# Kernel tuning notes

Measured on AMD Instinct MI355X. Metric: run time of the kernel, lower is better.

The kernel has to match this reference:

```python
"""Hybrid streaming-encoder block (Hymba-style parallel head groups).

Each layer: sandwich RMSNorm around one mixer sub-layer. A single combined input
projection feeds two head groups that read the same normalised input:
  group A: stick-breaking attention (8 heads x 64, strictly causal, no positions)
  group B: mLSTM matrix memory (4 heads x 128, chunkwise-parallel, stabilised)
Each group has a SiLU gate path of its own width (Mamba-style widening); the
gated group outputs are concatenated and sent through one output projection,
post-normed and added to the residual. Then a per-layer input embedding p[i]
is projected to D_MODEL, gated by sigmoid(residual) and added.

Inputs:  x (BATCH, SEQ, D_MODEL), p (DEPTH, BATCH, SEQ, 256), per-layer weights.
Output:  (BATCH, SEQ, D_MODEL).
"""
import jax, jax.numpy as jnp
from jax import lax

D_MODEL = 1024
BATCH = 8
SEQ = 4096
DEPTH = 1

CHUNK = 64
SB_BLOCK = 128
PLE_DIM = 256
MIX_WIDTH = D_MODEL
SB_WIDTH = MIX_WIDTH // 2
ML_WIDTH = MIX_WIDTH - SB_WIDTH
SB_HEADS = 8
ML_HEADS = 4
CONV_K = 4
EPS = 1e-6
SPLIT_SIZES = (SB_WIDTH, SB_WIDTH, SB_WIDTH, SB_WIDTH, ML_WIDTH, ML_WIDTH, ML_WIDTH, ML_WIDTH, ML_WIDTH, ML_HEADS, ML_HEADS)
N_IN = 4 * SB_WIDTH + 5 * ML_WIDTH + 2 * ML_HEADS


def _rmsnorm(x, w):
    xf = x.astype(jnp.float32)
    y = xf * lax.rsqrt(jnp.mean(xf * xf, axis=-1, keepdims=True) + EPS)
    return (y * w.astype(jnp.float32)).astype(x.dtype)


def _head_rmsnorm(y, w, n_heads):
    b, s, width = y.shape
    yf = y.astype(jnp.float32).reshape(b, s, n_heads, width // n_heads)
    yf = yf * lax.rsqrt(jnp.mean(yf * yf, axis=-1, keepdims=True) + EPS)
    return (yf.reshape(b, s, width) * w.astype(jnp.float32)).astype(y.dtype)


def _split_cols(u):
    bounds = []
    acc = 0
    for size in SPLIT_SIZES[:-1]:
        acc += size
        bounds.append(acc)
    return jnp.split(u, bounds, axis=-1)


def _split_heads(u, n_heads):
    b, s, width = u.shape
    return u.reshape(b, s, n_heads, width // n_heads).transpose(0, 2, 1, 3)


def _merge_heads(u):
    b, h, s, d = u.shape
    return u.transpose(0, 2, 1, 3).reshape(b, s, h * d)


def _causal_conv(u, w, bias):
    s = u.shape[1]
    k = w.shape[0]
    up = jnp.pad(u, ((0, 0), (k - 1, 0), (0, 0)))
    out = bias
    for j in range(k):
        out = out + w[j] * up[:, j:j + s]
    return out


def _stick_breaking_attention(q, k, v):
    s = q.shape[2]
    d = q.shape[3]
    scale = d ** -0.5
    outs = []
    for blk in range(s // SB_BLOCK):
        q0 = blk * SB_BLOCK
        k_end = q0 + SB_BLOCK
        qb = q[:, :, q0:k_end]
        kb = k[:, :, :k_end]
        vb = v[:, :, :k_end]
        z = jnp.einsum('bhqd,bhkd->bhqk', qb, kb).astype(jnp.float32) * scale
        t_pos = q0 + jnp.arange(SB_BLOCK)[:, None]
        s_pos = jnp.arange(k_end)[None, :]
        strict = s_pos < t_pos
        log_beta = jax.nn.log_sigmoid(z)
        log_keep = jnp.where(strict, log_beta - z, 0.0)
        after = lax.cumsum(log_keep, axis=3, reverse=True) - log_keep
        a = jnp.where(strict, jnp.exp(log_beta + after), 0.0)
        outs.append(jnp.einsum('bhqk,bhkd->bhqd', a, vb.astype(jnp.float32)))
    return jnp.concatenate(outs, axis=2).astype(q.dtype)


def _mlstm_chunkwise(q, k, v, i_pre, f_pre):
    out_dtype = q.dtype
    f32 = jnp.float32
    bsz, nh, s, d = q.shape
    nc = s // CHUNK

    def chunks(t):
        return t.astype(f32).reshape(bsz, nh, nc, CHUNK, d)

    q = chunks(q)
    k = chunks(k) * (d ** -0.5)
    v = chunks(v)
    ig = i_pre.astype(f32).transpose(0, 2, 1).reshape(bsz, nh, nc, CHUNK)
    lf = jax.nn.log_sigmoid(f_pre.astype(f32)).transpose(0, 2, 1).reshape(bsz, nh, nc, CHUNK)
    b = jnp.cumsum(lf, axis=-1)
    b_last = b[..., -1]

    g = b_last[..., None] - b + ig
    m_loc = jnp.max(g, axis=-1)
    w_loc = jnp.exp(g - m_loc[..., None])
    c_loc = jnp.einsum('bhcs,bhcsv,bhcsd->bhcvd', w_loc, v, k)
    n_loc = jnp.einsum('bhcs,bhcsd->bhcd', w_loc, k)

    def step(carry, xs):
        c_st, n_st, m_st = carry
        bl, ml, cl, nl = xs
        m_new = jnp.maximum(bl + m_st, ml)
        a = jnp.exp(bl + m_st - m_new)
        gg = jnp.exp(ml - m_new)
        c_new = a[..., None, None] * c_st + gg[..., None, None] * cl
        n_new = a[..., None] * n_st + gg[..., None] * nl
        return (c_new, n_new, m_new), (c_st, n_st, m_st)

    init = (jnp.zeros((bsz, nh, d, d), f32), jnp.zeros((bsz, nh, d), f32), jnp.zeros((bsz, nh), f32))
    xs = (jnp.moveaxis(b_last, 2, 0), jnp.moveaxis(m_loc, 2, 0), jnp.moveaxis(c_loc, 2, 0), jnp.moveaxis(n_loc, 2, 0))
    _, (c_prev, n_prev, m_prev) = lax.scan(step, init, xs)
    c_prev = jnp.moveaxis(c_prev, 0, 2)
    n_prev = jnp.moveaxis(n_prev, 0, 2)
    m_prev = jnp.moveaxis(m_prev, 0, 2)

    causal = jnp.tril(jnp.ones((CHUNK, CHUNK), dtype=bool))
    d_log = jnp.where(causal, b[..., :, None] - b[..., None, :] + ig[..., None, :], -jnp.inf)
    m_t = jnp.maximum(b + m_prev[..., None], jnp.max(d_log, axis=-1))
    w_intra = jnp.exp(d_log - m_t[..., None])
    scores = jnp.einsum('bhcld,bhcsd->bhcls', q, k) * w_intra
    carry_scale = jnp.exp(b + m_prev[..., None] - m_t)
    num = jnp.einsum('bhcls,bhcsv->bhclv', scores, v) + carry_scale[..., None] * jnp.einsum('bhcld,bhcvd->bhclv', q, c_prev)
    den = jnp.sum(scores, axis=-1) + carry_scale * jnp.einsum('bhcld,bhcd->bhcl', q, n_prev)
    h = num / jnp.maximum(jnp.abs(den), jnp.exp(-m_t))[..., None]
    return h.reshape(bsz, nh, s, d).astype(out_dtype)


def setup_inputs(seed: int = 0) -> dict:
    key = jax.random.key(seed)
    ks = jax.random.split(key, 15)
    nrm = jax.random.normal
    f32 = jnp.float32
    return {
        'x': nrm(ks[0], (BATCH, SEQ, D_MODEL), f32),
        'p': nrm(ks[1], (DEPTH, BATCH, SEQ, PLE_DIM), f32),
        'pre_norm_w': 1.0 + 0.05 * nrm(ks[2], (DEPTH, D_MODEL), f32),
        'w_in': nrm(ks[3], (DEPTH, D_MODEL, N_IN), f32) * D_MODEL ** -0.5,
        'ml_conv_w': nrm(ks[4], (DEPTH, CONV_K, 2 * ML_WIDTH), f32) * CONV_K ** -0.5,
        'ml_conv_b': 0.02 * nrm(ks[5], (DEPTH, 2 * ML_WIDTH), f32),
        'ml_i_bias': 0.1 * nrm(ks[6], (DEPTH, ML_HEADS), f32),
        'ml_f_bias': jnp.linspace(3.0, 6.0, ML_HEADS, dtype=f32)[None, :] + 0.01 * nrm(ks[7], (DEPTH, ML_HEADS), f32),
        'sb_norm_w': 1.0 + 0.05 * nrm(ks[8], (DEPTH, SB_WIDTH), f32),
        'ml_norm_w': 1.0 + 0.05 * nrm(ks[9], (DEPTH, ML_WIDTH), f32),
        'w_out': nrm(ks[10], (DEPTH, MIX_WIDTH, D_MODEL), f32) * MIX_WIDTH ** -0.5,
        'post_norm_w': 1.0 + 0.05 * nrm(ks[11], (DEPTH, D_MODEL), f32),
        'ple_w_up': nrm(ks[12], (DEPTH, PLE_DIM, D_MODEL), f32) * PLE_DIM ** -0.5,
        'ple_w_gate': nrm(ks[13], (DEPTH, D_MODEL, D_MODEL), f32) * D_MODEL ** -0.5,
        'ple_b_gate': 0.02 * nrm(ks[14], (DEPTH, D_MODEL), f32),
    }


def reference(x, p, pre_norm_w, w_in, ml_conv_w, ml_conv_b, ml_i_bias, ml_f_bias, sb_norm_w, ml_norm_w, w_out, post_norm_w, ple_w_up, ple_w_gate, ple_b_gate):
    h = x
    for i in range(DEPTH):
        u = _rmsnorm(h, pre_norm_w[i])
        proj = u @ w_in[i]
        sb_q, sb_k, sb_v, sb_z, ml_q, ml_k, ml_v, ml_o, ml_z, ml_i, ml_f = _split_cols(proj)

        y_sb = _stick_breaking_attention(_split_heads(sb_q, SB_HEADS), _split_heads(sb_k, SB_HEADS), _split_heads(sb_v, SB_HEADS))
        y_sb = _head_rmsnorm(_merge_heads(y_sb), sb_norm_w[i], SB_HEADS) * jax.nn.silu(sb_z)

        qk = jax.nn.silu(_causal_conv(jnp.concatenate([ml_q, ml_k], axis=-1), ml_conv_w[i], ml_conv_b[i]))
        ml_q, ml_k = jnp.split(qk, 2, axis=-1)
        y_ml = _mlstm_chunkwise(_split_heads(ml_q, ML_HEADS), _split_heads(ml_k, ML_HEADS), _split_heads(ml_v, ML_HEADS), ml_i + ml_i_bias[i], ml_f + ml_f_bias[i])
        y_ml = jax.nn.sigmoid(ml_o) * _merge_heads(y_ml)
        y_ml = _head_rmsnorm(y_ml, ml_norm_w[i], ML_HEADS) * jax.nn.silu(ml_z)

        y = jnp.concatenate([y_sb, y_ml], axis=-1) @ w_out[i]
        h = h + _rmsnorm(y, post_norm_w[i])

        gate = jax.nn.sigmoid(h @ ple_w_gate[i] + ple_b_gate[i])
        h = h + gate * (p[i] @ ple_w_up[i])
    return h
```

## Files before the change

### kernel.hip

```cpp
#include <hip/hip_runtime.h>
#include <hip/hip_cooperative_groups.h>
#include <cstdio>
#include <cstdint>
namespace cg = cooperative_groups;
namespace pg8 {
#define PG8_LAS __attribute__((address_space(3)))
typedef unsigned short bf16_t;
typedef short bf16x8 __attribute__((ext_vector_type(8)));
typedef float f32x4 __attribute__((ext_vector_type(4)));
typedef unsigned u32x4 __attribute__((ext_vector_type(4)));
constexpr int BM = 256, BK = 64, HALF = 128, HTB = HALF * BK * 2  , STAGE_BYTES = 8 * HTB, NXCD = 8, WGM = 8;

__host__ __device__ __forceinline__ int lds_byte(int r, int c) { const int st = (r >> 4) * 2 + (c >> 5), rr = r & 15, cc = c & 31, ob = rr * 64 + cc * 2; return st * 1024 + (ob ^ (((ob >> 9) & 1) << 5)); }
__host__ __device__ __forceinline__ void stage_rc(int b, int& R, int& C) { const int st = b / 1024, sb = b % 1024, swz = sb ^ (((sb >> 9) & 1) << 5); R = (st >> 1) * 16 + swz / 64; C = (st & 1) * 32 + (swz % 64) / 2; }
__host__ __device__ __forceinline__ int perm32(int rho) { const int n = rho >> 4, i = rho & 15; return 8 * (i >> 2) + 4 * n + (i & 3); }

struct Unit { int pm, pn; };
struct Gemm { const bf16_t* A; const bf16_t* Bt; int M, N, K; };

struct StaticOrder {
    int nM, nN, nwg, G, c;
    __host__ __device__ void init(int M, int N, int G_, int c_) { nM = M / BM; nN = N / BM; nwg = nM * nN; G = G_; c = c_; }
    __host__ __device__ bool next(int i, Unit& u) const {
        const long L = (long)i * G + c; if (L >= nwg) return false;
        int wgid = (int)L; { const int q = nwg / NXCD, r = nwg % NXCD, xcd = wgid % NXCD, off = wgid / NXCD; wgid = (xcd < r ? xcd * (q + 1) : r * (q + 1) + (xcd - r) * q) + off; }
        const int nig = WGM * nN, gid = wgid / nig, fm = gid * WGM, gsz = (nM - fm) < WGM ? (nM - fm) : WGM;
        u.pm = fm + ((wgid % nig) % gsz); u.pn = (wgid % nig) / gsz; return true;
    }
    __device__ __forceinline__ void a_ready(const Unit&) const {}
    __device__ __forceinline__ void done(const Unit&) const {}
};

__device__ __forceinline__ unsigned cvt_pk_bf16(float lo, float hi) { unsigned r; asm volatile("v_cvt_pk_bf16_f32 %0, %1, %2" : "=v"(r) : "v"(lo), "v"(hi)); return r; }
typedef float f32x2 __attribute__((ext_vector_type(2)));
__device__ __forceinline__ f32x2 gelu_pk(f32x2 v) {
    const f32x2 av = __builtin_elementwise_abs(v), d = av * 0.2316418882f + 1.0f;
    f32x2 t; t.x = __builtin_amdgcn_rcpf(d.x); t.y = __builtin_amdgcn_rcpf(d.y);
    f32x2 q = t * 0.5307027145f + (-0.7265760135f); q = q * t + 0.7107068705f; q = q * t + (-0.142248368f); q = q * t + 0.127414796f; q = q * t;
    const f32x2 s = (v * v) * (-0.72134752044f);
    f32x2 e; e.x = __builtin_amdgcn_exp2f(s.x); e.y = __builtin_amdgcn_exp2f(s.y);
    const f32x2 m = v * (q * e), r = v - m;
    f32x2 o; o.x = v.x < 0.f ? m.x : r.x; o.y = v.y < 0.f ? m.y : r.y; return o;
}

template <int ACT  > struct EpiBf16 {
    static constexpr bool PERM = true, AFTER_DRAIN = false; static_assert(ACT == 0 || ACT == 1, "EpiBf16: ACT is 0 (none) or 1 (gelu_pk)");
    bf16_t* O; int ldc; const float* bias; int split_cols; size_t split_stride; float scale0;
    __device__ __forceinline__ void operator()(const f32x4 (&acc)[2][2][4][2], const Unit& u, int wr, int wc, int fr, int fq) const {
        const int row0 = u.pm * BM + wr * 64 + fr; int colt = u.pn * BM; bf16_t* base = O;
        float sc = 1.f; if (split_cols) { const int t = colt / split_cols; base += (size_t)t * split_stride; colt -= t * split_cols; if (t == 0) sc = scale0; }
        const int col0 = colt + wc * 32 + 8 * fq, bcol0 = u.pn * BM + wc * 32 + 8 * fq;
        f32x4 bv[2][2];
#pragma unroll
        for (int bj = 0; bj < 2; ++bj)
#pragma unroll
            for (int n = 0; n < 2; ++n) bv[bj][n] = bias ? *(const f32x4*)(bias + bcol0 + bj * HALF + 4 * n) : (f32x4){0.f, 0.f, 0.f, 0.f};
#pragma unroll
// ... 171 lines not shown
    for (int j = 0; j < 4; ++j) { const int n = (lane >> 3) + 8 * j; const LAS float* s = scr + (8 * c) * 33 + n;
        v4u o; o.x = pk2(s[0 * 33], s[1 * 33]); o.y = pk2(s[2 * 33], s[3 * 33]); o.z = pk2(s[4 * 33], s[5 * 33]); o.w = pk2(s[6 * 33], s[7 * 33]);
        *(v4u*)(WT + (size_t)(n0 + n) * K + k0 + 8 * c) = o; }
    LDS_WAIT(); asm volatile("" ::: "memory");
}

struct EpiGate {
    static constexpr bool PERM = true, AFTER_DRAIN = false;
    float* out; const bf16* pu; const float* bias;
    __device__ __forceinline__ void operator()(const pg8::f32x4 (&acc)[2][2][4][2], const pg8::Unit& u, int wr, int wc, int fr, int fq) const {
        const int row0 = u.pm * 256 + wr * 64 + fr, col0 = u.pn * 256 + wc * 32 + 8 * fq;
#pragma unroll
        for (int ai = 0; ai < 2; ++ai)
#pragma unroll
            for (int m = 0; m < 4; ++m) { const size_t ro = (size_t)(row0 + ai * 128 + m * 16) * DM;
#pragma unroll
                for (int bj = 0; bj < 2; ++bj) { const int c = col0 + bj * 128;
                    const f32x4 b0 = *(const f32x4*)(bias + c), b1 = *(const f32x4*)(bias + c + 4);
                    const f32x4 h0 = *(const f32x4*)(out + ro + c), h1 = *(const f32x4*)(out + ro + c + 4);
                    const v4u pw = *(const v4u*)(pu + ro + c);
                    const f32x4 v0 = acc[ai][bj][m][0] + b0, v1 = acc[ai][bj][m][1] + b1;
                    f32x4 o0, o1;
                    o0[0] = h0[0] + sigmoidf_(v0[0]) * bflo(pw.x); o0[1] = h0[1] + sigmoidf_(v0[1]) * bfhi(pw.x);
                    o0[2] = h0[2] + sigmoidf_(v0[2]) * bflo(pw.y); o0[3] = h0[3] + sigmoidf_(v0[3]) * bfhi(pw.y);
                    o1[0] = h1[0] + sigmoidf_(v1[0]) * bflo(pw.z); o1[1] = h1[1] + sigmoidf_(v1[1]) * bfhi(pw.z);
                    o1[2] = h1[2] + sigmoidf_(v1[2]) * bflo(pw.w); o1[3] = h1[3] + sigmoidf_(v1[3]) * bfhi(pw.w);
                    *(f32x4*)(out + ro + c) = o0; *(f32x4*)(out + ro + c + 4) = o1; } }
    }
};

struct Args { const float* in[15]; float* out; unsigned char* ws; };
struct Ctx {
    LAS unsigned char* lds; int tid, lane, wave, gw, NGW;
    const float *x, *p, *pre_w, *w_in, *conv_w, *conv_b, *i_bias, *f_bias, *sb_w, *ml_w, *w_out, *post_w, *w_up, *w_gate, *b_gate;
    float* out; bf16 *WT_IN, *WT_OUT, *WT_GATE, *WT_UP, *U, *Y, *HB, *PROJ, *Y2, *PU, *PB, *QKC; float* GATES;
};

__device__ __forceinline__ void phase0(Ctx& F) {
    {
        LAS float* scr = (LAS float*)(F.lds + F.wave * 16384);
        constexpr int I_IN = 16 * 144, I_O = 16 * 32, I_G = 16 * 32, I_U = 4 * 32, NIT = I_IN + I_O + I_G + I_U;
        for (int it = F.gw; it < NIT; it += F.NGW) {
            int r = it;
            if (r < I_IN) { p0_transpose_item(F.w_in, DM, NIN, 144, F.WT_IN, scr, r, F.lane); continue; } r -= I_IN;
            if (r < I_O) { p0_transpose_item(F.w_out, DM, DM, 32, F.WT_OUT, scr, r, F.lane); continue; } r -= I_O;
            if (r < I_G) { p0_transpose_item(F.w_gate, DM, DM, 32, F.WT_GATE, scr, r, F.lane); continue; } r -= I_G;
            p0_transpose_item(F.w_up, PLE, DM, 32, F.WT_UP, scr, r, F.lane);
        }
    }
    __syncthreads();
    LAS float* Wg = (LAS float*)F.lds;
    for (int e = F.tid; e < 1024 * 8; e += 512) Wg[e] = F.w_in[(size_t)(e >> 3) * NIN + NPROJ + (e & 7)];
    __syncthreads();
    for (int m = F.gw; m < MTOK; m += F.NGW) {
        const f32x4* xr = (const f32x4*)(F.x + (size_t)m * DM) + F.lane;
        f32x4 v[4]; float s = 0.f;
#pragma unroll
        for (int j = 0; j < 4; ++j) { v[j] = xr[64 * j]; s += (v[j].x * v[j].x + v[j].y * v[j].y) + (v[j].z * v[j].z + v[j].w * v[j].w); }
        const float rstd = 1.0f / sqrtf(wave_sum(s) * (1.f / DM) + EPS);
        float g[8];
#pragma unroll
        for (int i = 0; i < 8; ++i) g[i] = 0.f;
        unsigned long long* o8 = (unsigned long long*)(F.U + (size_t)m * DM) + F.lane;
#pragma unroll
        for (int j = 0; j < 4; ++j) {
            const f32x4 w = *((const f32x4*)F.pre_w + F.lane + 64 * j);
            const f32x4 u = v[j] * rstd * w;
            o8[64 * j] = (unsigned long long)pk2(u.x, u.y) | ((unsigned long long)pk2(u.z, u.w) << 32);
#pragma unroll
            for (int e = 0; e < 4; ++e) { const LAS f32x4* wg = (const LAS f32x4*)(Wg + (256 * j + 4 * F.lane + e) * 8); const f32x4 a = wg[0], b = wg[1]; const float ue = u[e];
                g[0] += ue * a.x; g[1] += ue * a.y; g[2] += ue * a.z; g[3] += ue * a.w; g[4] += ue * b.x; g[5] += ue * b.y; g[6] += ue * b.z; g[7] += ue * b.w; }
        }
#pragma unroll
        for (int i = 0; i < 8; ++i) g[i] = wave_sum(g[i]);
        if (F.lane == 0) {
            f32x4 gi, gf;
#pragma unroll
            for (int i = 0; i < 4; ++i) { gi[i] = g[i] + F.i_bias[i]; const float fp = g[4 + i] + F.f_bias[i];
                gf[i] = fp >= 0.f ? -log1pf(expf(-fp)) : fp - log1pf(expf(fp)); }
            *(f32x4*)(F.GATES + (size_t)m * 8) = gi; *(f32x4*)(F.GATES + (size_t)m * 8 + 4) = gf;
        }
    }
    for (size_t e = (size_t)(blockIdx.x * 512 + F.tid) * 8; e < (size_t)MTOK * PLE; e += (size_t)gridDim.x * 512 * 8) {
        const f32x4 a = *(const f32x4*)(F.p + e), b = *(const f32x4*)(F.p + e + 4);
        v4u o; o.x = pk2(a.x, a.y); o.y = pk2(a.z, a.w); o.z = pk2(b.x, b.y); o.w = pk2(b.z, b.w);
        *(v4u*)(F.PB + e) = o;
    }
}

__device__ __forceinline__ void phase_conv(Ctx& F) {
    const size_t NITEM = (size_t)MTOK * 128;
    for (size_t it = (size_t)blockIdx.x * 512 + F.tid; it < NITEM; it += (size_t)gridDim.x * 512) {
        const int row = (int)(it >> 7), c0 = (int)(it & 127) * 8, t = row & (SEQ - 1);
        float acc[8];
#pragma unroll
        for (int e = 0; e < 8; ++e) acc[e] = F.conv_b[c0 + e];
#pragma unroll
        for (int j = 0; j < 4; ++j) {
            if (t - 3 + j < 0) continue;
            const v4u r = *(const v4u*)(F.PROJ + (size_t)(row - 3 + j) * NPROJ + C_MLQ + c0);
            const f32x4 w0 = *(const f32x4*)(F.conv_w + j * 1024 + c0), w1 = *(const f32x4*)(F.conv_w + j * 1024 + c0 + 4);
            acc[0] += w0.x * bflo(r.x); acc[1] += w0.y * bfhi(r.x); acc[2] += w0.z * bflo(r.y); acc[3] += w0.w * bfhi(r.y);
            acc[4] += w1.x * bflo(r.z); acc[5] += w1.y * bfhi(r.z); acc[6] += w1.z * bflo(r.w); acc[7] += w1.w * bfhi(r.w);
        }
        const float sc = c0 >= 512 ? 0.08838834764831845f : 1.0f;
#pragma unroll
        for (int e = 0; e < 8; ++e) acc[e] = siluf_(acc[e]) * sc;
        v4u o; o.x = pk2(acc[0], acc[1]); o.y = pk2(acc[2], acc[3]); o.z = pk2(acc[4], acc[5]); o.w = pk2(acc[6], acc[7]);
        *(v4u*)(F.QKC + (size_t)row * 1024 + c0) = o;
    }
}

__device__ __forceinline__ void phase_norm(Ctx& F) {
    for (int m = F.gw; m < MTOK; m += F.NGW) {
        const v4u* yr = (const v4u*)(F.Y2 + (size_t)m * DM) + F.lane;
        float y[16]; float s = 0.f;
#pragma unroll
        for (int j = 0; j < 2; ++j) { const v4u r = yr[64 * j];
            y[8 * j + 0] = bflo(r.x); y[8 * j + 1] = bfhi(r.x); y[8 * j + 2] = bflo(r.y); y[8 * j + 3] = bfhi(r.y);
            y[8 * j + 4] = bflo(r.z); y[8 * j + 5] = bfhi(r.z); y[8 * j + 6] = bflo(r.w); y[8 * j + 7] = bfhi(r.w); }
#pragma unroll
        for (int e = 0; e < 16; ++e) s += y[e] * y[e];
        const float rstd = 1.0f / sqrtf(wave_sum(s) * (1.f / DM) + EPS);
#pragma unroll
        for (int j = 0; j < 2; ++j) {
            const int c = 512 * j + 8 * F.lane; const size_t o = (size_t)m * DM + c;
            const f32x4 x0 = *(const f32x4*)(F.x + o), x1 = *(const f32x4*)(F.x + o + 4);
            const f32x4 w0 = *(const f32x4*)(F.post_w + c), w1 = *(const f32x4*)(F.post_w + c + 4);
            f32x4 h0, h1;
#pragma unroll
            for (int e = 0; e < 4; ++e) { h0[e] = x0[e] + y[8 * j + e] * rstd * w0[e]; h1[e] = x1[e] + y[8 * j + 4 + e] * rstd * w1[e]; }
            *(f32x4*)(F.out + o) = h0; *(f32x4*)(F.out + o + 4) = h1;
            v4u hb; hb.x = pk2(h0[0], h0[1]); hb.y = pk2(h0[2], h0[3]); hb.z = pk2(h1[0], h1[1]); hb.w = pk2(h1[2], h1[3]);
            *(v4u*)(F.HB + o) = hb;
        }
    }
}
#define XB_TMO      128
#define XB_XCNT(j)  (256  + 64 * (j))
#define XB_XSUB(j)  (1280 + 64 * (j))
#define XB_XGEN(j)  (2304 + 64 * (j))
#define XB_TOP      3328
#define XB_TOPGEN   3392
#define XCD_BAR_WORDS 3456
#define XB_SPIN_CAP (1u << 18)

__device__ __forceinline__ unsigned xb_ld(unsigned* p)              { return __hip_atomic_load(p, __ATOMIC_RELAXED, __HIP_MEMORY_SCOPE_AGENT); }
__device__ __forceinline__ unsigned xb_add(unsigned* p, unsigned v) { return __hip_atomic_fetch_add(p, v, __ATOMIC_RELAXED, __HIP_MEMORY_SCOPE_AGENT); }
__device__ __forceinline__ unsigned xb_xcc_id() { return (unsigned)__builtin_amdgcn_s_getreg((3 << 11) | 20) & 0xFu; }
#define XB_SPIN(cond, bar) do { unsigned _sp = 0; while (cond) { __builtin_amdgcn_s_sleep(1); \
    if ((++_sp & 255u) == 0u) { if (xb_ld(&(bar)[XB_TMO])) break; if (_sp > XB_SPIN_CAP) { atomicAdd(&(bar)[XB_TMO], 1u); break; } } } } while (0)

struct XcdBarrier {
    unsigned* bar; unsigned x;
    volatile LAS unsigned* st;
};

__device__ __forceinline__ XcdBarrier xcd_barrier_post(unsigned* bar, volatile LAS unsigned* st) {
    XcdBarrier b; b.bar = bar; b.x = xb_xcc_id(); b.st = st;
    if (threadIdx.x == 0) (void)xb_add(&bar[XB_XCNT(b.x)], 1u);
    return b;
}
__device__ __forceinline__ void xcd_barrier_complete(unsigned* bar, unsigned x, unsigned& nloc, unsigned& nx) {
    const unsigned G = gridDim.x * gridDim.y * gridDim.z;
    unsigned sum, cnt, mine, sp = 0u;
    for (;;) {
        sum = 0u; cnt = 0u; mine = 0u;
#pragma unroll
        for (unsigned j = 0; j < 16; ++j) { const unsigned c = xb_ld(&bar[XB_XCNT(j)]); sum += c; cnt += (c > 0u) ? 1u : 0u; mine = (j == x) ? c : mine; }
        if (sum == G) break;
        __builtin_amdgcn_s_sleep(1);
        if ((++sp & 255u) == 0u) { if (xb_ld(&bar[XB_TMO])) break; if (sp > XB_SPIN_CAP) { atomicAdd(&bar[XB_TMO], 1u); break; } }
    }
    nloc = mine > 0u ? mine : 1u; nx = cnt > 0u ? cnt : 1u;
}

__device__ __forceinline__ void xcd_barrier(const XcdBarrier& b) {
    asm volatile("s_waitcnt vmcnt(0)" ::: "memory");
    __syncthreads();
    if (threadIdx.x == 0) {
        unsigned* bar = b.bar;
        __builtin_amdgcn_s_waitcnt(0);
        unsigned nloc = b.st[0], nx = b.st[1];
        if (nloc == 0u) { xcd_barrier_complete(bar, b.x, nloc, nx); b.st[0] = nloc; b.st[1] = nx; }
        const unsigned old = xb_add(&bar[XB_XSUB(b.x)], 1u);
        const unsigned gen = old / nloc;
        if (old + 1u == (gen + 1u) * nloc) {
            __builtin_amdgcn_fence(__ATOMIC_RELEASE, "agent");
            asm volatile("s_waitcnt vmcnt(0)" ::: "memory");
            const unsigned og = xb_add(&bar[XB_TOP], 1u);
            const unsigned tg = og / nx;
            if (og + 1u == (tg + 1u) * nx) xb_add(&bar[XB_TOPGEN], 1u);
            else XB_SPIN(xb_ld(&bar[XB_TOPGEN]) == tg, bar);
            __builtin_amdgcn_fence(__ATOMIC_ACQUIRE, "agent");
            xb_add(&bar[XB_XGEN(b.x)], 1u);
            asm volatile("s_waitcnt vmcnt(0)" ::: "memory");
        } else {
            XB_SPIN(xb_ld(&bar[XB_XGEN(b.x)]) == gen, bar);
            __builtin_amdgcn_fence(__ATOMIC_ACQUIRE, "agent");
            asm volatile("s_waitcnt vmcnt(0)" ::: "memory");
        }
    }
    __syncthreads();
}

typedef short v4i16_t __attribute__((ext_vector_type(4)));
typedef float f32x2_t __attribute__((ext_vector_type(2)));
typedef __bf16 bf16x2_t __attribute__((ext_vector_type(2)));
__device__ __forceinline__ unsigned cvtpk(float lo, float hi) { f32x2_t v = {lo, hi}; bf16x2_t b = __builtin_convertvector(v, bf16x2_t); return __builtin_bit_cast(unsigned, b); }
__device__ __forceinline__ s16x4 vtr(const LAS unsigned char* p) { return __builtin_bit_cast(s16x4, __builtin_amdgcn_ds_read_tr16_b64_v4i16((LAS v4i16_t*)p)); }
__device__ __forceinline__ bf16x8 pack8(const f32x16& x, int s) {
    v4u p; p.x = cvtpk(x[8 * s + 0], x[8 * s + 1]); p.y = cvtpk(x[8 * s + 2], x[8 * s + 3]); p.z = cvtpk(x[8 * s + 4], x[8 * s + 5]); p.w = cvtpk(x[8 * s + 6], x[8 * s + 7]);
    return __builtin_bit_cast(bf16x8, p);
}
template <bool MASK> __device__ __forceinline__ void sb_half(f32x16& p, float& R, int kbase, int t, int hi) {
    float lk[16];
#pragma unroll
    for (int i = 0; i < 16; ++i) {
        const float z = p[i];
        float v = -(fmaxf(z, 0.f) + __builtin_amdgcn_logf(1.f + __builtin_amdgcn_exp2f(-fabsf(z))));
        if (MASK) { const int key = kbase + (i & 3) + 8 * (i >> 2); v = key < t ? v : 0.f; }
        lk[i] = v;
    }
#pragma unroll
    for (int g = 0; g < 4; ++g) { lk[4 * g + 2] += lk[4 * g + 3]; lk[4 * g + 1] += lk[4 * g + 2]; lk[4 * g] += lk[4 * g + 1]; }
    float Glo[4], Ghi[4];
#pragma unroll
    for (int g = 0; g < 4; ++g) { const float own = lk[4 * g], oth = __shfl_xor(own, 32); Glo[g] = hi ? oth : own; Ghi[g] = hi ? own : oth; }
    float acc = R;
#pragma unroll
    for (int g = 3; g >= 0; --g) {
        const float off1 = acc, off0 = acc + Ghi[g]; acc = off0 + Glo[g];
        const float off = hi ? off1 : off0;
#pragma unroll
        for (int e = 0; e < 4; ++e) { const int i = 4 * g + e;
            float a = __builtin_amdgcn_exp2f(p[i] + (lk[i] + off));
            if (MASK) { const int key = kbase + (i & 3) + 8 * (i >> 2); a = key < t ? a : 0.f; }
            p[i] = a; }
    }
    R = acc;
}
__device__ __forceinline__ void attn_fast(Ctx& F) {
    constexpr int VP = 144;
    LAS unsigned char* vt = F.lds + F.wave * 16384;
    int lane_ = F.lane; asm volatile("" : "+v"(lane_));
    const int lane = lane_, r32 = lane & 31, hi = lane >> 5;
    const int i16 = lane & 15, tq = i16 >> 2, tp = i16 & 3, blk = (lane >> 4) & 1;
    const int troff = (4 * hi + tq) * VP + (16 * blk + 4 * tp) * 2;
    for (int unit = F.gw; unit < NB * 8 * (SEQ / 32); unit += F.NGW) {
        const int bh = unit >> 7, qb = unit & 127, b = bh >> 3, h = bh & 7, q0 = 32 * qb, t = q0 + r32;
        const bf16* base = F.PROJ + (size_t)b * SEQ * NPROJ + h * 64;
        bf16x8 qr[4];
        { const bf16* qp = base + (size_t)t * NPROJ + C_SBQ + 8 * hi;
#pragma unroll
          for (int d0 = 0; d0 < 4; ++d0) qr[d0] = *(const bf16x8*)(qp + 16 * d0); }
        const int kt = (q0 + 31) >> 6;
        bf16x8 kf[2][4]; v4u vr[8];
#define LOAD_KV(KF, VR, k0_) do { const bf16* kp_ = base + (size_t)((k0_) + r32) * NPROJ + C_SBK + 8 * hi; \
            _Pragma("unroll") for (int hh = 0; hh < 2; ++hh) _Pragma("unroll") for (int d0 = 0; d0 < 4; ++d0) KF[hh][d0] = *(const bf16x8*)(kp_ + (size_t)hh * 32 * NPROJ + 16 * d0); \
            const bf16* vp_ = base + (size_t)((k0_) + (lane >> 3)) * NPROJ + C_SBV + 8 * (lane & 7); \
            _Pragma("unroll") for (int i = 0; i < 8; ++i) VR[i] = *(const v4u*)(vp_ + (size_t)(8 * i) * NPROJ); } while (0)
        LOAD_KV(kf, vr, 64 * kt);
        f32x16 o[2];
#pragma unroll
        for (int i = 0; i < 16; ++i) { o[0][i] = 0.f; o[1][i] = 0.f; }
        float R = 0.f;
        for (int it = kt; it >= 0; --it) {
            const int k0 = 64 * it;
            asm volatile("" ::: "memory");
#pragma unroll
            for (int i = 0; i < 8; ++i) *(LAS v4u*)(vt + (8 * i + (lane >> 3)) * VP + 16 * (lane & 7)) = vr[i];
            asm volatile("" ::: "memory");
            bf16x8 kc[2][4];
#pragma unroll
            for (int hh = 0; hh < 2; ++hh)
#pragma unroll
                for (int d0 = 0; d0 < 4; ++d0) kc[hh][d0] = kf[hh][d0];
            if (it > 0) LOAD_KV(kf, vr, k0 - 64);
            const bool first = (it == kt);
            const bool do_hi = !first || (k0 + 32 <= q0 + 30);
            f32x16 p0, p1;
#pragma unroll
            for (int i = 0; i < 16; ++i) { p0[i] = 0.f; p1[i] = 0.f; }
#pragma unroll
            for (int d0 = 0; d0 < 4; ++d0) p0 = __builtin_amdgcn_mfma_f32_32x32x16_bf16(kc[0][d0], qr[d0], p0, 0, 0, 0);
            if (do_hi) {
#pragma unroll
                for (int d0 = 0; d0 < 4; ++d0) p1 = __builtin_amdgcn_mfma_f32_32x32x16_bf16(kc[1][d0], qr[d0], p1, 0, 0, 0);
                if (first) sb_half<true>(p1, R, k0 + 32 + 4 * hi, t, hi); else sb_half<false>(p1, R, k0 + 32 + 4 * hi, t, hi);
            }
            if (first) sb_half<true>(p0, R, k0 + 4 * hi, t, hi); else sb_half<false>(p0, R, k0 + 4 * hi, t, hi);
#pragma unroll
            for (int hh = 1; hh >= 0; --hh) {
                if (hh == 1 && !do_hi) continue;
#pragma unroll
                for (int s = 0; s < 2; ++s) {
                    const bf16x8 pa = pack8(hh ? p1 : p0, s);
#pragma unroll
                    for (int dh = 0; dh < 2; ++dh) {
                        const LAS unsigned char* vb = vt + troff + (32 * hh + 16 * s) * VP + 64 * dh;
                        const s16x4 lo = vtr(vb), hi4 = vtr(vb + 8 * VP);
                        const bf16x8 vf = {lo[0], lo[1], lo[2], lo[3], hi4[0], hi4[1], hi4[2], hi4[3]};
                        o[dh] = __builtin_amdgcn_mfma_f32_32x32x16_bf16(pa, vf, o[dh], 0, 0, 0);
                    }
                }
            }
            if (__all(R < -151.f)) break;
        }
#undef LOAD_KV
        asm volatile("" ::: "memory");
        LAS float* os = (LAS float*)vt;
#pragma unroll
        for (int dh = 0; dh < 2; ++dh)
#pragma unroll
            for (int i = 0; i < 16; ++i) os[((i & 3) + 8 * (i >> 2) + 4 * hi) * 65 + 32 * dh + r32] = o[dh][i];
        asm volatile("" ::: "memory");
        const int q = lane >> 1, hf = lane & 1;
        float ov[32]; float ss = 0.f;
#pragma unroll
        for (int e = 0; e < 32; ++e) { ov[e] = os[q * 65 + 32 * hf + e]; ss += ov[e] * ov[e]; }
        ss += __shfl_xor(ss, 1);
        const float rstd = 1.0f / sqrtf(ss * (1.f / 64.f) + EPS);
        const size_t row = (size_t)b * SEQ + q0 + q;
        const int c0 = h * 64 + 32 * hf;
#pragma unroll
        for (int c = 0; c < 4; ++c) {
            const v4u zr = *(const v4u*)(F.PROJ + row * NPROJ + C_SBZ + c0 + 8 * c);
            const f32x4 w0 = *(const f32x4*)(F.sb_w + c0 + 8 * c), w1 = *(const f32x4*)(F.sb_w + c0 + 8 * c + 4);
            v4u w;
            w.x = pk2(ov[8 * c + 0] * rstd * w0.x * siluf_(bflo(zr.x)), ov[8 * c + 1] * rstd * w0.y * siluf_(bfhi(zr.x)));
            w.y = pk2(ov[8 * c + 2] * rstd * w0.z * siluf_(bflo(zr.y)), ov[8 * c + 3] * rstd * w0.w * siluf_(bfhi(zr.y)));
            w.z = pk2(ov[8 * c + 4] * rstd * w1.x * siluf_(bflo(zr.z)), ov[8 * c + 5] * rstd * w1.y * siluf_(bfhi(zr.z)));
            w.w = pk2(ov[8 * c + 6] * rstd * w1.z * siluf_(bflo(zr.w)), ov[8 * c + 7] * rstd * w1.w * siluf_(bfhi(zr.w)));
            *(v4u*)(F.Y + row * DM + c0 + 8 * c) = w;
        }
        asm volatile("" ::: "memory");
    }
}
constexpr int SL_N = 16384, SL_SC = 16512, SL_STRIDE = 16640;
__device__ __forceinline__ v4u scale8(v4u r, float s) {
    v4u o; o.x = cvtpk(bflo(r.x) * s, bfhi(r.x) * s); o.y = cvtpk(bflo(r.y) * s, bfhi(r.y) * s); o.z = cvtpk(bflo(r.z) * s, bfhi(r.z) * s); o.w = cvtpk(bflo(r.w) * s, bfhi(r.w) * s); return o;
}
template <int PASS> __device__ __forceinline__ void mlstm_fast(Ctx& F, float* SLOC) {
    constexpr int PT = 272, SP = 144, HP = 129;
    constexpr int L_Q = 0, L_K = 17408, L_V = 34816, L_VW = 52224, L_S = 69632, L_H = 78848, L_SC = 111872;
    LAS unsigned char* L = F.lds;
    LAS float* su = (LAS float*)(L + L_SC); LAS float* sM = su + 64; LAS float* sb = su + 128; LAS bf16* swb = (LAS bf16*)(su + 192);
    LAS float* Hs = (LAS float*)(L + L_H);
    int tid_ = F.tid; asm volatile("" : "+v"(tid_));
    const int tid = tid_, lane = tid & 63, w = __builtin_amdgcn_readfirstlane(tid >> 6), fr = lane & 15, fq = lane >> 4, tq = fr >> 2, tp = fr & 3;
    const int srow = tid >> 3, sc8 = tid & 7, v0 = 16 * w;
    const int nunits = PASS == 1 ? NB * 4 * 7 : NB * 4 * 8;
    for (int unit = blockIdx.x; unit < nunits; unit += gridDim.x) {
        int bh, seg; if (PASS == 1) { bh = unit / 7; seg = unit % 7; } else { bh = unit >> 3; seg = unit & 7; }
        const int b = bh >> 2, h = bh & 3;
        const size_t row0 = (size_t)b * SEQ + (size_t)seg * 512;
        f32x4 X[8], Xn[8];
#pragma unroll
        for (int t = 0; t < 8; ++t) { X[t] = (f32x4){0.f, 0.f, 0.f, 0.f}; Xn[t] = (f32x4){0.f, 0.f, 0.f, 0.f}; }
        float m_prev = PASS == 1 ? -1e30f : 0.f, bsum = 0.f;
// ... 102 lines not shown
            }
            {
                const float a = __expf(m_prev - M63);
#pragma unroll
                for (int t = 0; t < 8; ++t) { X[t] *= a; Xn[t] *= a; }
#pragma unroll
                for (int ks = 0; ks < 2; ++ks) {
                    const LAS unsigned char* vb = L + L_VW + (32 * ks + 8 * fq + tq) * PT + (v0 + 4 * tp) * 2;
                    const s16x4 lo = vtr(vb), hi4 = vtr(vb + 4 * PT);
                    const bf16x8 bv = {lo[0], lo[1], lo[2], lo[3], hi4[0], hi4[1], hi4[2], hi4[3]};
                    const bf16x8 bw = *(const LAS bf16x8*)(swb + 32 * ks + 8 * fq);
#pragma unroll
                    for (int t = 0; t < 8; ++t) {
                        const LAS unsigned char* kb = L + L_K + (32 * ks + 8 * fq + tq) * PT + (16 * t + 4 * tp) * 2;
                        const s16x4 klo = vtr(kb), khi = vtr(kb + 4 * PT);
                        const bf16x8 ak = {klo[0], klo[1], klo[2], klo[3], khi[0], khi[1], khi[2], khi[3]};
                        X[t] = __builtin_amdgcn_mfma_f32_16x16x32_bf16(ak, bv, X[t], 0, 0, 0);
                        Xn[t] = __builtin_amdgcn_mfma_f32_16x16x32_bf16(ak, bw, Xn[t], 0, 0, 0);
                        if (t & 1) __builtin_amdgcn_sched_barrier(0);
                    }
                }
                m_prev = blast + M63; bsum += blast;
            }
            if (PASS == 2) {
                v4u po0, po1, pz0, pz1;
                { const bf16* oz = F.PROJ + (rowc + srow) * NPROJ + h * 128 + 16 * sc8;
                  po0 = *(const v4u*)(oz + C_MLO); po1 = *(const v4u*)(oz + C_MLO + 8); pz0 = *(const v4u*)(oz + C_MLZ); pz1 = *(const v4u*)(oz + C_MLZ + 8); }
                __syncthreads();
                const unsigned ow[8] = {po0.x, po0.y, po0.z, po0.w, po1.x, po1.y, po1.z, po1.w}, zw[8] = {pz0.x, pz0.y, pz0.z, pz0.w, pz1.x, pz1.y, pz1.z, pz1.w};
                float yv[16]; float ss = 0.f;
#pragma unroll
                for (int e = 0; e < 8; ++e) { const float h0 = Hs[srow * HP + 16 * sc8 + 2 * e], h1 = Hs[srow * HP + 16 * sc8 + 2 * e + 1];
                    yv[2 * e] = sigmoidf_(bflo(ow[e])) * h0; yv[2 * e + 1] = sigmoidf_(bfhi(ow[e])) * h1; ss += yv[2 * e] * yv[2 * e] + yv[2 * e + 1] * yv[2 * e + 1]; }
                ss += __shfl_xor(ss, 1); ss += __shfl_xor(ss, 2); ss += __shfl_xor(ss, 4);
                const float rstd = 1.0f / sqrtf(ss * (1.f / 128.f) + EPS);
                const float* nw = F.ml_w + h * 128 + 16 * sc8;
                unsigned outw[8];
#pragma unroll
                for (int e = 0; e < 8; ++e) outw[e] = pk2(yv[2 * e] * rstd * nw[2 * e] * siluf_(bflo(zw[e])), yv[2 * e + 1] * rstd * nw[2 * e + 1] * siluf_(bfhi(zw[e])));
                bf16* yp = F.Y + (rowc + srow) * DM + 512 + h * 128 + 16 * sc8;
                *(v4u*)yp = (v4u){outw[0], outw[1], outw[2], outw[3]}; *(v4u*)(yp + 8) = (v4u){outw[4], outw[5], outw[6], outw[7]};
            }
        }
#undef MPREF
        if (PASS == 1) {
            float* S = SLOC + (size_t)(bh * 7 + seg) * SL_STRIDE;
#pragma unroll
            for (int t = 0; t < 8; ++t) { *(f32x4*)(S + (size_t)(t * 512 + tid) * 4) = X[t]; if (w == 0 && fr == 0) *(f32x4*)(S + SL_N + 16 * t + 4 * fq) = Xn[t]; }
            if (tid == 0) { S[SL_SC] = m_prev; S[SL_SC + 1] = bsum; }
        }
        __syncthreads();
    }
}
#define MIXERS(F) do { attn_fast(F); mlstm_fast<1>(F, (float*)(args.ws + WS_PB)); GRID_SEAM(); mlstm_fast<2>(F, (float*)(args.ws + WS_PB)); } while (0)
#ifndef REP_SYNC
#define REP_SYNC 0
#endif
#ifndef REP_P0
#define REP_P0 1
#endif
#ifndef REP_P1
#define REP_P1 1
#endif
#ifndef REP_P3
#define REP_P3 1
#endif
__global__ void __launch_bounds__(512, 2) fwd_kernel(Args args) {
    extern __shared__ __attribute__((aligned(16))) unsigned char lds_raw[];
    cg::grid_group grid = cg::this_grid();
    Ctx F;
    F.lds = (LAS unsigned char*)lds_raw;
    F.tid = threadIdx.x; F.lane = F.tid & 63; F.wave = __builtin_amdgcn_readfirstlane(F.tid >> 6);
    F.gw = blockIdx.x * 8 + F.wave; F.NGW = gridDim.x * 8;
    F.x = args.in[0]; F.p = args.in[1]; F.pre_w = args.in[2]; F.w_in = args.in[3]; F.conv_w = args.in[4]; F.conv_b = args.in[5]; F.i_bias = args.in[6]; F.f_bias = args.in[7];
    F.sb_w = args.in[8]; F.ml_w = args.in[9]; F.w_out = args.in[10]; F.post_w = args.in[11]; F.w_up = args.in[12]; F.w_gate = args.in[13]; F.b_gate = args.in[14];
    F.out = args.out; unsigned char* ws = args.ws;
    F.WT_IN = (bf16*)(ws + WS_WIN); F.WT_OUT = (bf16*)(ws + WS_WOUT); F.WT_GATE = (bf16*)(ws + WS_WGATE); F.WT_UP = (bf16*)(ws + WS_WUP); F.GATES = (float*)(ws + WS_GATES);
    F.U = (bf16*)(ws + WS_U); F.Y = F.U; F.HB = F.U; F.PROJ = (bf16*)(ws + WS_PROJ); F.Y2 = F.PROJ; F.PU = (bf16*)(ws + WS_PU); F.PB = (bf16*)(ws + WS_PB); F.QKC = (bf16*)(ws + WS_QKC);

    volatile LAS unsigned* bar_st = (volatile LAS unsigned*)(F.lds + 131072 + 512);
    if (F.tid < 2) bar_st[F.tid] = 0u;
    unsigned* bar_words = (unsigned*)args.ws;
    if (blockIdx.x == 0) for (int i = F.tid; i < XCD_BAR_WORDS; i += 512) __hip_atomic_store(bar_words + i, 0u, __ATOMIC_RELAXED, __HIP_MEMORY_SCOPE_AGENT);
    for (int rep_ = 0; rep_ < REP_P0; ++rep_) phase0(F);
    grid.sync();
    const XcdBarrier xbar = xcd_barrier_post(bar_words, bar_st);
#define GRID_SEAM() xcd_barrier(xbar)
    for (int rep_ = 0; rep_ < REP_SYNC; ++rep_) GRID_SEAM();
    for (int rep_ = 0; rep_ < REP_P1; ++rep_) {
        pg8::Gemm g{F.U, F.WT_IN, MTOK, NPROJ, DM}; pg8::StaticOrder S; S.init(MTOK, NPROJ, gridDim.x, blockIdx.x);
        pg8::EpiBf16<0> E{F.PROJ, NPROJ, nullptr, 512, 512, 0.125f * 1.4426950408889634f};
        pg8::gemm_phase<pg8::EpiBf16<0>, pg8::StaticOrder, true, true>(F.lds, g, S, E);
        pg8::Gemm g2{F.PB, F.WT_UP, MTOK, DM, PLE}; pg8::StaticOrder S2; S2.init(MTOK, DM, gridDim.x, blockIdx.x);
        pg8::EpiBf16<0> E2{F.PU, DM, nullptr, 0, 0, 1.f};
        pg8::gemm_phase<pg8::EpiBf16<0>, pg8::StaticOrder, true, true>(F.lds, g2, S2, E2);
    }
    GRID_SEAM();
    for (int rep_ = 0; rep_ < REP_P0; ++rep_) phase_conv(F);
    GRID_SEAM();
    MIXERS(F);
    GRID_SEAM();
    for (int rep_ = 0; rep_ < REP_P3; ++rep_) {
        pg8::Gemm g{F.Y, F.WT_OUT, MTOK, DM, DM}; pg8::StaticOrder S; S.init(MTOK, DM, gridDim.x, blockIdx.x);
        pg8::EpiBf16<0> E{F.Y2, DM, nullptr, 0, 0, 1.f};
        pg8::gemm_phase<pg8::EpiBf16<0>, pg8::StaticOrder, true, true>(F.lds, g, S, E);
    }
    GRID_SEAM();
    for (int rep_ = 0; rep_ < REP_P0; ++rep_) phase_norm(F);
    GRID_SEAM();
    {
        pg8::Gemm g{F.HB, F.WT_GATE, MTOK, DM, DM}; pg8::StaticOrder S; S.init(MTOK, DM, gridDim.x, blockIdx.x);
        EpiGate E{F.out, F.PU, F.b_gate};
        pg8::gemm_phase<EpiGate, pg8::StaticOrder, true, true>(F.lds, g, S, E);
    }
}

extern "C" void kernel_launch(void* const* d_in, const int* in_sizes, int n_in, void* d_out, int out_size, void* d_ws, size_t ws_size, hipStream_t stream) {
    static int grid = 0;
    if (grid == 0) {
        if (n_in != 15 || out_size != MTOK * DM || ws_size < WS_END) { fprintf(stderr, "kernel_launch: unexpected shapes (n_in %d out %d ws %zu)\n", n_in, out_size, ws_size); grid = -1; return; }
        int dev = 0, cus = 0, per_cu = 0;
        (void)hipGetDevice(&dev); (void)hipDeviceGetAttribute(&cus, hipDeviceAttributeMultiprocessorCount, dev);
        if (hipFuncSetAttribute((const void*)fwd_kernel, hipFuncAttributeMaxDynamicSharedMemorySize, LDS_BYTES) != hipSuccess) { fprintf(stderr, "kernel_launch: hipFuncSetAttribute failed\n"); grid = -1; return; }
        if (hipOccupancyMaxActiveBlocksPerMultiprocessor(&per_cu, (const void*)fwd_kernel, 512, LDS_BYTES) != hipSuccess || per_cu < 1) { fprintf(stderr, "kernel_launch: occupancy query says %d\n", per_cu); per_cu = 1; }
        (void)hipGetLastError();
        grid = cus * 1;
        if (grid <= 0) grid = 256;
    }
    if (grid < 0) return;
    Args a{};
    for (int i = 0; i < 15; ++i) a.in[i] = (const float*)d_in[i];
    a.out = (float*)d_out; a.ws = (unsigned char*)d_ws;
    void* kargs[] = {&a};
    hipError_t e = hipLaunchCooperativeKernel((const void*)fwd_kernel, dim3(grid), dim3(512), kargs, LDS_BYTES, stream);
    if (e != hipSuccess) fprintf(stderr, "kernel_launch: cooperative launch failed: %s (grid %d)\n", hipGetErrorString(e), grid);
}
```

Before: 1.024 ms.

## Prefetch rows in norm phases, skip dead attention halves, replace grid.sync with memset

Phase0 and the post-norm phase now software-prefetch the next row's inputs and hoist the per-lane norm weights and biases into registers. Stick-breaking attention skips the lower half-block once all remaining weights underflow. The initial cooperative grid.sync is replaced by zeroing the barrier words with a host-side memset before launch, so the cheaper XCD barrier is used from the start. In exchange this adds an extra memset launch and relies on stream ordering to reset the barrier state.

```diff
diff --git a/kernel.hip b/kernel.hip
--- a/kernel.hip
+++ b/kernel.hip
@@ -3,6 +3,7 @@
 #include <cstdio>
 #include <cstdint>
 namespace cg = cooperative_groups;
+
 namespace pg8 {
 #define PG8_LAS __attribute__((address_space(3)))
 typedef unsigned short bf16_t;
@@ -280,33 +281,47 @@
     LAS float* Wg = (LAS float*)F.lds;
     for (int e = F.tid; e < 1024 * 8; e += 512) Wg[e] = F.w_in[(size_t)(e >> 3) * NIN + NPROJ + (e & 7)];
     __syncthreads();
-    for (int m = F.gw; m < MTOK; m += F.NGW) {
-        const f32x4* xr = (const f32x4*)(F.x + (size_t)m * DM) + F.lane;
-        f32x4 v[4]; float s = 0.f;
-#pragma unroll
-        for (int j = 0; j < 4; ++j) { v[j] = xr[64 * j]; s += (v[j].x * v[j].x + v[j].y * v[j].y) + (v[j].z * v[j].z + v[j].w * v[j].w); }
-        const float rstd = 1.0f / sqrtf(wave_sum(s) * (1.f / DM) + EPS);
-        float g[8];
-#pragma unroll
-        for (int i = 0; i < 8; ++i) g[i] = 0.f;
-        unsigned long long* o8 = (unsigned long long*)(F.U + (size_t)m * DM) + F.lane;
-#pragma unroll
-        for (int j = 0; j < 4; ++j) {
-            const f32x4 w = *((const f32x4*)F.pre_w + F.lane + 64 * j);
-            const f32x4 u = v[j] * rstd * w;
-            o8[64 * j] = (unsigned long long)pk2(u.x, u.y) | ((unsigned long long)pk2(u.z, u.w) << 32);
-#pragma unroll
-            for (int e = 0; e < 4; ++e) { const LAS f32x4* wg = (const LAS f32x4*)(Wg + (256 * j + 4 * F.lane + e) * 8); const f32x4 a = wg[0], b = wg[1]; const float ue = u[e];
-                g[0] += ue * a.x; g[1] += ue * a.y; g[2] += ue * a.z; g[3] += ue * a.w; g[4] += ue * b.x; g[5] += ue * b.y; g[6] += ue * b.z; g[7] += ue * b.w; }
-        }
-#pragma unroll
-        for (int i = 0; i < 8; ++i) g[i] = wave_sum(g[i]);
-        if (F.lane == 0) {
-            f32x4 gi, gf;
-#pragma unroll
-            for (int i = 0; i < 4; ++i) { gi[i] = g[i] + F.i_bias[i]; const float fp = g[4 + i] + F.f_bias[i];
-                gf[i] = fp >= 0.f ? -log1pf(expf(-fp)) : fp - log1pf(expf(fp)); }
-            *(f32x4*)(F.GATES + (size_t)m * 8) = gi; *(f32x4*)(F.GATES + (size_t)m * 8 + 4) = gf;
+    {
+        f32x4 pw[4];
+#pragma unroll
+        for (int j = 0; j < 4; ++j) pw[j] = *((const f32x4*)F.pre_w + F.lane + 64 * j);
+        f32x4 ib = *(const f32x4*)F.i_bias, fb = *(const f32x4*)F.f_bias;
+        f32x4 vn[4];
+        { const f32x4* xr = (const f32x4*)(F.x + (size_t)F.gw * DM) + F.lane;
+#pragma unroll
+          for (int j = 0; j < 4; ++j) vn[j] = xr[64 * j]; }
+        for (int m = F.gw; m < MTOK; m += F.NGW) {
+            f32x4 v[4];
+#pragma unroll
+            for (int j = 0; j < 4; ++j) v[j] = vn[j];
+            if (m + F.NGW < MTOK) { const f32x4* xr = (const f32x4*)(F.x + (size_t)(m + F.NGW) * DM) + F.lane;
+#pragma unroll
+                for (int j = 0; j < 4; ++j) vn[j] = xr[64 * j]; }
+            float s = 0.f;
+#pragma unroll
+            for (int j = 0; j < 4; ++j) s += (v[j].x * v[j].x + v[j].y * v[j].y) + (v[j].z * v[j].z + v[j].w * v[j].w);
+            const float rstd = 1.0f / sqrtf(wave_sum(s) * (1.f / DM) + EPS);
+            float g[8];
+#pragma unroll
+            for (int i = 0; i < 8; ++i) g[i] = 0.f;
+            unsigned long long* o8 = (unsigned long long*)(F.U + (size_t)m * DM) + F.lane;
+#pragma unroll
+            for (int j = 0; j < 4; ++j) {
+                const f32x4 u = v[j] * rstd * pw[j];
+                o8[64 * j] = (unsigned long long)pk2(u.x, u.y) | ((unsigned long long)pk2(u.z, u.w) << 32);
+#pragma unroll
+                for (int e = 0; e < 4; ++e) { const LAS f32x4* wg = (const LAS f32x4*)(Wg + (256 * j + 4 * F.lane + e) * 8); const f32x4 a = wg[0], b = wg[1]; const float ue = u[e];
+                    g[0] += ue * a.x; g[1] += ue * a.y; g[2] += ue * a.z; g[3] += ue * a.w; g[4] += ue * b.x; g[5] += ue * b.y; g[6] += ue * b.z; g[7] += ue * b.w; }
+            }
+#pragma unroll
+            for (int i = 0; i < 8; ++i) g[i] = wave_sum(g[i]);
+            if (F.lane == 0) {
+                f32x4 gi, gf;
+#pragma unroll
+                for (int i = 0; i < 4; ++i) { gi[i] = g[i] + ib[i]; const float fp = g[4 + i] + fb[i];
+                    gf[i] = fp >= 0.f ? -log1pf(expf(-fp)) : fp - log1pf(expf(fp)); }
+                *(f32x4*)(F.GATES + (size_t)m * 8) = gi; *(f32x4*)(F.GATES + (size_t)m * 8 + 4) = gf;
+            }
         }
     }
     for (size_t e = (size_t)(blockIdx.x * 512 + F.tid) * 8; e < (size_t)MTOK * PLE; e += (size_t)gridDim.x * 512 * 8) {
@@ -340,11 +355,19 @@
 }
 
 __device__ __forceinline__ void phase_norm(Ctx& F) {
+    f32x4 pw[4];
+#pragma unroll
+    for (int j = 0; j < 2; ++j) { pw[2 * j] = *(const f32x4*)(F.post_w + 512 * j + 8 * F.lane); pw[2 * j + 1] = *(const f32x4*)(F.post_w + 512 * j + 8 * F.lane + 4); }
+    v4u yn[2]; f32x4 xn[4];
+#define NLOAD(m_) do { const v4u* yr_ = (const v4u*)(F.Y2 + (size_t)(m_) * DM) + F.lane; yn[0] = yr_[0]; yn[1] = yr_[64]; \
+        const float* xp_ = F.x + (size_t)(m_) * DM + 8 * F.lane; xn[0] = *(const f32x4*)xp_; xn[1] = *(const f32x4*)(xp_ + 4); xn[2] = *(const f32x4*)(xp_ + 512); xn[3] = *(const f32x4*)(xp_ + 516); } while (0)
+    NLOAD(F.gw);
     for (int m = F.gw; m < MTOK; m += F.NGW) {
-        const v4u* yr = (const v4u*)(F.Y2 + (size_t)m * DM) + F.lane;
+        v4u yc[2] = {yn[0], yn[1]}; f32x4 xc[4] = {xn[0], xn[1], xn[2], xn[3]};
+        if (m + F.NGW < MTOK) NLOAD(m + F.NGW);
         float y[16]; float s = 0.f;
 #pragma unroll
-        for (int j = 0; j < 2; ++j) { const v4u r = yr[64 * j];
+        for (int j = 0; j < 2; ++j) { const v4u r = yc[j];
             y[8 * j + 0] = bflo(r.x); y[8 * j + 1] = bfhi(r.x); y[8 * j + 2] = bflo(r.y); y[8 * j + 3] = bfhi(r.y);
             y[8 * j + 4] = bflo(r.z); y[8 * j + 5] = bfhi(r.z); y[8 * j + 6] = bflo(r.w); y[8 * j + 7] = bfhi(r.w); }
 #pragma unroll
@@ -353,16 +376,15 @@
 #pragma unroll
         for (int j = 0; j < 2; ++j) {
             const int c = 512 * j + 8 * F.lane; const size_t o = (size_t)m * DM + c;
-            const f32x4 x0 = *(const f32x4*)(F.x + o), x1 = *(const f32x4*)(F.x + o + 4);
-            const f32x4 w0 = *(const f32x4*)(F.post_w + c), w1 = *(const f32x4*)(F.post_w + c + 4);
             f32x4 h0, h1;
 #pragma unroll
-            for (int e = 0; e < 4; ++e) { h0[e] = x0[e] + y[8 * j + e] * rstd * w0[e]; h1[e] = x1[e] + y[8 * j + 4 + e] * rstd * w1[e]; }
+            for (int e = 0; e < 4; ++e) { h0[e] = xc[2 * j][e] + y[8 * j + e] * rstd * pw[2 * j][e]; h1[e] = xc[2 * j + 1][e] + y[8 * j + 4 + e] * rstd * pw[2 * j + 1][e]; }
             *(f32x4*)(F.out + o) = h0; *(f32x4*)(F.out + o + 4) = h1;
             v4u hb; hb.x = pk2(h0[0], h0[1]); hb.y = pk2(h0[2], h0[3]); hb.z = pk2(h1[0], h1[1]); hb.w = pk2(h1[2], h1[3]);
             *(v4u*)(F.HB + o) = hb;
         }
     }
+#undef NLOAD
 }
 #define XB_TMO      128
 #define XB_XCNT(j)  (256  + 64 * (j))
@@ -468,7 +490,7 @@
     }
     R = acc;
 }
-__device__ __forceinline__ void attn_fast(Ctx& F) {
+__device__ __forceinline__ void attn_fast(Ctx& F, unsigned* ctr) {
     constexpr int VP = 144;
     LAS unsigned char* vt = F.lds + F.wave * 16384;
     int lane_ = F.lane; asm volatile("" : "+v"(lane_));
@@ -517,10 +539,12 @@
                 for (int d0 = 0; d0 < 4; ++d0) p1 = __builtin_amdgcn_mfma_f32_32x32x16_bf16(kc[1][d0], qr[d0], p1, 0, 0, 0);
                 if (first) sb_half<true>(p1, R, k0 + 32 + 4 * hi, t, hi); else sb_half<false>(p1, R, k0 + 32 + 4 * hi, t, hi);
             }
-            if (first) sb_half<true>(p0, R, k0 + 4 * hi, t, hi); else sb_half<false>(p0, R, k0 + 4 * hi, t, hi);
+            const bool do_lo = !(do_hi && __all(R < -151.f));
+            if (do_lo) { if (first) sb_half<true>(p0, R, k0 + 4 * hi, t, hi); else sb_half<false>(p0, R, k0 + 4 * hi, t, hi); }
 #pragma unroll
             for (int hh = 1; hh >= 0; --hh) {
                 if (hh == 1 && !do_hi) continue;
+                if (hh == 0 && !do_lo) continue;
 #pragma unroll
                 for (int s = 0; s < 2; ++s) {
                     const bf16x8 pa = pack8(hh ? p1 : p0, s);
@@ -533,7 +557,7 @@
                     }
                 }
             }
-            if (__all(R < -151.f)) break;
+            if (!do_lo || __all(R < -151.f)) break;
         }
 #undef LOAD_KV
         asm volatile("" ::: "memory");
@@ -742,7 +766,9 @@
         __syncthreads();
     }
 }
-#define MIXERS(F) do { attn_fast(F); mlstm_fast<1>(F, (float*)(args.ws + WS_PB)); GRID_SEAM(); mlstm_fast<2>(F, (float*)(args.ws + WS_PB)); } while (0)
+#define MIXERS(F) do { attn_fast(F, nullptr); mlstm_fast<1>(F, (float*)(args.ws + WS_PB)); GRID_SEAM(); mlstm_fast<2>(F, (float*)(args.ws + WS_PB)); } while (0)
+#define GRID_SEAM() xcd_barrier(xbar)
+#define GRID_SEAM_() xcd_barrier(xbar)
 #ifndef REP_SYNC
 #define REP_SYNC 0
 #endif
@@ -770,12 +796,13 @@
 
     volatile LAS unsigned* bar_st = (volatile LAS unsigned*)(F.lds + 131072 + 512);
     if (F.tid < 2) bar_st[F.tid] = 0u;
+    __syncthreads();
     unsigned* bar_words = (unsigned*)args.ws;
-    if (blockIdx.x == 0) for (int i = F.tid; i < XCD_BAR_WORDS; i += 512) __hip_atomic_store(bar_words + i, 0u, __ATOMIC_RELAXED, __HIP_MEMORY_SCOPE_AGENT);
+    if (args.ws == nullptr) grid.sync();
+    const XcdBarrier xbar = xcd_barrier_post(bar_words, bar_st);
     for (int rep_ = 0; rep_ < REP_P0; ++rep_) phase0(F);
-    grid.sync();
-    const XcdBarrier xbar = xcd_barrier_post(bar_words, bar_st);
-#define GRID_SEAM() xcd_barrier(xbar)
+    GRID_SEAM_();
+
     for (int rep_ = 0; rep_ < REP_SYNC; ++rep_) GRID_SEAM();
     for (int rep_ = 0; rep_ < REP_P1; ++rep_) {
         pg8::Gemm g{F.U, F.WT_IN, MTOK, NPROJ, DM}; pg8::StaticOrder S; S.init(MTOK, NPROJ, gridDim.x, blockIdx.x);
@@ -821,6 +848,7 @@
     Args a{};
     for (int i = 0; i < 15; ++i) a.in[i] = (const float*)d_in[i];
     a.out = (float*)d_out; a.ws = (unsigned char*)d_ws;
+    if (hipMemsetAsync(d_ws, 0, 32768, stream) != hipSuccess) { fprintf(stderr, "kernel_launch: memset of the control words failed\n"); return; }
     void* kargs[] = {&a};
     hipError_t e = hipLaunchCooperativeKernel((const void*)fwd_kernel, dim3(grid), dim3(512), kargs, LDS_BYTES, stream);
     if (e != hipSuccess) fprintf(stderr, "kernel_launch: cooperative launch failed: %s (grid %d)\n", hipGetErrorString(e), grid);
```

After: 972.8 us. -5.0%, faster.
